# Kernel optimization log

Hardware: AMD Instinct MI355X
Metric: run time of the kernel (lower is better)

## Reference

```python
"""One inference step (prompt group + sample group, shared weights) of a 4-layer hybrid causal decoder trunk.

Layer i uses token mixer (i mod 2): even layers = chunked causal gMLP spatial gating (mixer A),
odd layers = multi-scale causal pooling mixer (mixer B). Every layer is followed by a gated
ConvFFN channel mixer (causal depthwise conv, width 3, on the gate branch). Pre-RMSNorm before
every sub-layer, plain residual adds, one final RMSNorm.

Inputs:
  x_prompt        (BATCH, SEQ, D_MODEL)            positions 0..SEQ-1
  x_sample        (DEC_BATCH, DEC_SEQ, D_MODEL)    positions PAST_LEN..PAST_LEN+DEC_SEQ-1
  state_pool      (N_B, DEC_BATCH, POOL_BUF, D_MODEL)  last 15 normed input rows of each pooling layer
  state_ffn_conv  (DEPTH, DEC_BATCH, CONV_W-1, D_FF)   last 2 gate up-projected rows of each ConvFFN
  weights (see setup_inputs)
Outputs (tuple):
  y_prompt            (BATCH, SEQ, D_MODEL)
  y_sample            (DEC_BATCH, DEC_SEQ, D_MODEL)
  gmlp_v_sample       (N_A, DEC_BATCH, DEC_SEQ, D_V)      normed v rows of the open chunk starting at PAST_LEN
  pool_prompt         (N_B, BATCH, POOL_BUF, D_MODEL)
  pool_sample         (N_B, DEC_BATCH, POOL_BUF, D_MODEL)
  ffn_conv_prompt     (DEPTH, BATCH, CONV_W-1, D_FF)
  ffn_conv_sample     (DEPTH, DEC_BATCH, CONV_W-1, D_FF)
"""
import jax, jax.numpy as jnp
from jax import lax

D_MODEL = 1024
BATCH = 8
SEQ = 2048
DEPTH = 4
DEC_BATCH = 128
DEC_SEQ = 4
PAST_LEN = 16384

EPS = 1e-6
N_A = (DEPTH + 1) // 2
N_B = DEPTH // 2
CHUNK = 128
D_V = 2 * D_MODEL
H_A = 8
HD_A = D_V // H_A
POOL_WINDOWS = (2, 4, 8, 16)
N_POOL_GROUPS = len(POOL_WINDOWS)
GD_B = D_MODEL // N_POOL_GROUPS
POOL_BUF = max(POOL_WINDOWS) - 1
D_FF = 2816
CONV_W = 3


def rmsnorm(x, g):
    xf = x.astype(jnp.float32)
    y = xf * lax.rsqrt(jnp.mean(xf * xf, axis=-1, keepdims=True) + EPS)
    return (y * g.astype(jnp.float32)).astype(x.dtype)


def gmlp_mixer(h, w_in, g_v, w_s, b_s, w_out):
    """Chunked causal spatial gating. h: (B,T,D); chunks start at position 0 of h (128-aligned)."""
    B, T, _ = h.shape
    z = jax.nn.gelu(jnp.einsum('btd,de->bte', h, w_in))
    u, v = jnp.split(z, 2, axis=-1)
    v = rmsnorm(v, g_v)
    n_chunks = -(-T // CHUNK)
    pad = n_chunks * CHUNK - T
    vp = jnp.pad(v, ((0, 0), (0, pad), (0, 0))).reshape(B, n_chunks, CHUNK, H_A, HD_A)
    mask = jnp.tril(jnp.ones((CHUNK, CHUNK), dtype=w_s.dtype))
    ws = w_s * mask[None]
    s = jnp.einsum('hij,bcjhe->bcihe', ws, vp) + jnp.transpose(b_s)[None, None, :, :, None]
    s = s.reshape(B, n_chunks * CHUNK, D_V)[:, :T]
    y = jnp.einsum('bte,ed->btd', u * s, w_out)
    return y, v


def pool_mixer(h, buf, start_pos, w_pool, scale):
    """Multi-scale trailing mean minus identity. h: (B,T,D); buf: (B,POOL_BUF,D) previous rows."""
    B, T, D = h.shape
    L = POOL_BUF
    hc = jnp.concatenate([buf.astype(h.dtype), h], axis=1).astype(jnp.float32)
    c = jnp.pad(jnp.cumsum(hc, axis=1), ((0, 0), (1, 0), (0, 0)))
    pos = start_pos + jnp.arange(T)
    end = c[:, L + 1:]
    means = []
    for g, w in enumerate(POOL_WINDOWS):
        sl = slice(g * GD_B, (g + 1) * GD_B)
        begin = c[:, L + 1 - w:L + 1 - w + T, sl]
        cnt = jnp.minimum(w, pos + 1).astype(jnp.float32)[None, :, None]
        means.append((end[..., sl] - begin) / cnt)
    mean = jnp.concatenate(means, axis=-1)
    p = (mean - hc[:, L:]).astype(h.dtype).reshape(B, T, N_POOL_GROUPS, GD_B)
    y = jnp.einsum('btgc,gce->btge', p, w_pool).reshape(B, T, D)
    return y * scale, hc[:, -L:].astype(h.dtype)


def conv_ffn(h, buf, w_gate, w_val, conv_w, conv_b, w_down):
    """Gated FFN with causal depthwise conv (width 3) on the gate branch before SiLU."""
    T = h.shape[1]
    a = jnp.einsum('btd,df->btf', h, w_gate)
    val = jnp.einsum('btd,df->btf', h, w_val)
    ac = jnp.concatenate([buf.astype(a.dtype), a], axis=1)
    conv = conv_b + conv_w[0] * ac[:, 0:T]
    for k in range(1, CONV_W):
        conv = conv + conv_w[k] * ac[:, k:k + T]
    y = jnp.einsum('btf,fd->btd', jax.nn.silu(conv) * val, w_down)
    return y, ac[:, -(CONV_W - 1):]


def trunk(x, start_pos, pool_bufs, conv_bufs, norm_mix, norm_ffn, norm_final,
          w_in_a, g_v_a, w_s_a, b_s_a, w_out_a, w_pool_b, scale_b,
          w_gate, w_val, conv_w, conv_b, w_down):
    v_rows, pool_new, conv_new = [], [], []
    for i in range(DEPTH):
        h = rmsnorm(x, norm_mix[i])
        j = i // 2
        if i % 2 == 0:
            y, v = gmlp_mixer(h, w_in_a[j], g_v_a[j], w_s_a[j], b_s_a[j], w_out_a[j])
            v_rows.append(v)
        else:
            y, pb = pool_mixer(h, pool_bufs[j], start_pos, w_pool_b[j], scale_b[j])
            pool_new.append(pb)
        x = x + y
        h = rmsnorm(x, norm_ffn[i])
        y, cb = conv_ffn(h, conv_bufs[i], w_gate[i], w_val[i], conv_w[i], conv_b[i], w_down[i])
        conv_new.append(cb)
        x = x + y
    return rmsnorm(x, norm_final), jnp.stack(v_rows), jnp.stack(pool_new), jnp.stack(conv_new)


def setup_inputs(seed: int = 0) -> dict:
    key = jax.random.key(seed)
    ks = jax.random.split(key, 20)
    f32 = jnp.float32
    nrm = lambda k, shape, s: jax.random.normal(k, shape, f32) * s
    return {
        "x_prompt": nrm(ks[0], (BATCH, SEQ, D_MODEL), 1.0),
        "x_sample": nrm(ks[1], (DEC_BATCH, DEC_SEQ, D_MODEL), 1.0),
        "state_pool": nrm(ks[2], (N_B, DEC_BATCH, POOL_BUF, D_MODEL), 1.0),
        "state_ffn_conv": nrm(ks[3], (DEPTH, DEC_BATCH, CONV_W - 1, D_FF), 0.5),
        "norm_mix": 1.0 + nrm(ks[4], (DEPTH, D_MODEL), 0.05),
        "norm_ffn": 1.0 + nrm(ks[5], (DEPTH, D_MODEL), 0.05),
        "norm_final": 1.0 + nrm(ks[6], (D_MODEL,), 0.05),
        "w_in_a": nrm(ks[7], (N_A, D_MODEL, 2 * D_V), D_MODEL ** -0.5),
        "g_v_a": 1.0 + nrm(ks[8], (N_A, D_V), 0.05),
        "w_s_a": nrm(ks[9], (N_A, H_A, CHUNK, CHUNK), CHUNK ** -0.5),
        "b_s_a": 1.0 + nrm(ks[10], (N_A, H_A, CHUNK), 0.05),
        "w_out_a": nrm(ks[11], (N_A, D_V, D_MODEL), D_V ** -0.5),
        "w_pool_b": nrm(ks[12], (N_B, N_POOL_GROUPS, GD_B, GD_B), GD_B ** -0.5),
        "scale_b": 1.0 + nrm(ks[13], (N_B, D_MODEL), 0.1),
        "w_gate": nrm(ks[14], (DEPTH, D_MODEL, D_FF), D_MODEL ** -0.5),
        "w_val": nrm(ks[15], (DEPTH, D_MODEL, D_FF), D_MODEL ** -0.5),
        "conv_w": nrm(ks[16], (DEPTH, CONV_W, D_FF), CONV_W ** -0.5),
        "conv_b": nrm(ks[17], (DEPTH, D_FF), 0.01),
        "w_down": nrm(ks[18], (DEPTH, D_FF, D_MODEL), D_FF ** -0.5),
    }


def reference(x_prompt, x_sample, state_pool, state_ffn_conv, norm_mix, norm_ffn, norm_final,
              w_in_a, g_v_a, w_s_a, b_s_a, w_out_a, w_pool_b, scale_b,
              w_gate, w_val, conv_w, conv_b, w_down):
    weights = (norm_mix, norm_ffn, norm_final, w_in_a, g_v_a, w_s_a, b_s_a, w_out_a,
               w_pool_b, scale_b, w_gate, w_val, conv_w, conv_b, w_down)
    pool0 = jnp.zeros((N_B, BATCH, POOL_BUF, D_MODEL), x_prompt.dtype)
    conv0 = jnp.zeros((DEPTH, BATCH, CONV_W - 1, D_FF), x_prompt.dtype)
    y_prompt, _, pool_prompt, ffn_conv_prompt = trunk(x_prompt, 0, pool0, conv0, *weights)
    y_sample, gmlp_v_sample, pool_sample, ffn_conv_sample = trunk(
        x_sample, PAST_LEN, state_pool, state_ffn_conv, *weights)
    return (y_prompt, y_sample, gmlp_v_sample, pool_prompt, pool_sample, ffn_conv_prompt, ffn_conv_sample)
```

## Files before the change

### kernel.hip

```cpp
#include <hip/hip_runtime.h>
#include <cstdio>
#include <cstdint>
namespace pg8 {
#define PG8_LAS __attribute__((address_space(3)))
typedef unsigned short bf16_t;
typedef short bf16x8 __attribute__((ext_vector_type(8)));
typedef float f32x4 __attribute__((ext_vector_type(4)));
typedef unsigned u32x4 __attribute__((ext_vector_type(4)));
constexpr int BM = 256, BK = 64, HALF = 128, HTB = HALF * BK * 2  , STAGE_BYTES = 8 * HTB, NXCD = 8, WGM = 8;

__host__ __device__ __forceinline__ int lds_byte(int r, int c) { const int st = (r >> 4) * 2 + (c >> 5), rr = r & 15, cc = c & 31, ob = rr * 64 + cc * 2; return st * 1024 + (ob ^ (((ob >> 9) & 1) << 5)); }
__host__ __device__ __forceinline__ void stage_rc(int b, int& R, int& C) { const int st = b / 1024, sb = b % 1024, swz = sb ^ (((sb >> 9) & 1) << 5); R = (st >> 1) * 16 + swz / 64; C = (st & 1) * 32 + (swz % 64) / 2; }
__host__ __device__ __forceinline__ int perm32(int rho) { const int n = rho >> 4, i = rho & 15; return 8 * (i >> 2) + 4 * n + (i & 3); }

struct Unit { int pm, pn; };
struct Gemm { const bf16_t* A; const bf16_t* Bt; int M, N, K; };

struct StaticOrder {
    int nM, nN, nwg, G, c;
    __host__ __device__ void init(int M, int N, int G_, int c_) { nM = M / BM; nN = N / BM; nwg = nM * nN; G = G_; c = c_; }
    __host__ __device__ bool next(int i, Unit& u) const {
        const long L = (long)i * G + c; if (L >= nwg) return false;
        int wgid = (int)L; { const int q = nwg / NXCD, r = nwg % NXCD, xcd = wgid % NXCD, off = wgid / NXCD; wgid = (xcd < r ? xcd * (q + 1) : r * (q + 1) + (xcd - r) * q) + off; }
        const int nig = WGM * nN, gid = wgid / nig, fm = gid * WGM, gsz = (nM - fm) < WGM ? (nM - fm) : WGM;
// ... 116 lines not shown
#undef PG8_LDA
#undef PG8_LDB
#undef PG8_MMA
#undef PG8_WAIT_V
#undef PG8_WAIT_L
#undef PG8_BAR
#undef PG8_SCHED
}
}

constexpr int DM = 1024, DV = 2048, DFF = 2816, NGV = 2 * DFF, NIN = 2 * DV;
constexpr int MP = 16384, MS = 512, MT = MP + MS;
constexpr int SEQ = 2048;
constexpr float EPS = 1e-6f;
constexpr int NWAVES = 8;
constexpr int NPHASE = 22;

constexpr size_t O_Y = 0, O_GV = 17301504, O_PP = 19398656, O_PS = 19644416, O_CP = 23576576, O_CS = 23756800, O_END = 26640384;

constexpr size_t MiB = 1u << 20;
constexpr size_t WS_CTL = 0, CTL_ZERO_BYTES = 65536;
constexpr size_t WS_RSS0 = 1 * MiB, WS_RSS1 = 3 * MiB;
constexpr size_t WS_VSS = 5 * MiB;
constexpr size_t WS_WIN = 8 * MiB, WS_WOUT = 24 * MiB, WS_WGV = 32 * MiB, WS_WDN = 76 * MiB, WS_WPL = 98 * MiB;
constexpr size_t WS_XB = 99 * MiB;
constexpr size_t WS_U = 132 * MiB, WS_V = 198 * MiB;
constexpr size_t WS_GT = WS_U;
constexpr size_t WS_TAIL = 224 * MiB, WS_HEAD = 230 * MiB;
constexpr size_t WS_XH = 244 * MiB;
constexpr size_t WS_WM = 264 * MiB;
constexpr size_t WS_END = 265 * MiB;

constexpr int LDS_BYTES = 155648;
constexpr int MISC_OFF = 155648 - 256;

#define GAS __attribute__((address_space(1)))
#define LAS __attribute__((address_space(3)))
// ... 5 lines not shown
typedef short bf16x8 __attribute__((ext_vector_type(8)));
typedef __bf16 bf16x2_t __attribute__((ext_vector_type(2)));
#define LDS_WAIT() asm volatile("s_waitcnt lgkmcnt(0)" ::: "memory")
#define VM_WAIT() asm volatile("s_waitcnt vmcnt(0)" ::: "memory")

__device__ __forceinline__ unsigned pk2(float lo, float hi) { f32x2 v = {lo, hi}; bf16x2_t b = __builtin_convertvector(v, bf16x2_t); return __builtin_bit_cast(unsigned, b); }
__device__ __forceinline__ float bf_lo(unsigned w) { return __builtin_bit_cast(float, w << 16); }
__device__ __forceinline__ float bf_hi(unsigned w) { return __builtin_bit_cast(float, w & 0xffff0000u); }
__device__ __forceinline__ float wave_sum(float v) {
#pragma unroll
    for (int o = 1; o < 64; o <<= 1) v += __shfl_xor(v, o);
    return v;
}
__device__ __forceinline__ float sum4(f32x4 a) { return (a.x + a.y) + (a.z + a.w); }
__device__ __forceinline__ float dot4(f32x4 a) { return (a.x * a.x + a.y * a.y) + (a.z * a.z + a.w * a.w); }
__device__ __forceinline__ float rowscale16(const float* rss, int row) {
    const f32x4 a = *(const f32x4*)(rss + (size_t)row * 4);
    return __builtin_amdgcn_rsqf(sum4(a) * (1.0f / 1024.0f) + EPS);
}
__device__ __forceinline__ float gelu_t(float x) {
    const float e = __builtin_amdgcn_exp2f(x * (-2.3022082f + -0.1029432f * x * x));
    return x * __builtin_amdgcn_rcpf(1.0f + e);
}
__device__ __forceinline__ float silu_f(float x) {
    const float e = __builtin_amdgcn_exp2f(x * -1.4426950409f);
    return x * __builtin_amdgcn_rcpf(1.0f + e);
}
template <int CTRL> __device__ __forceinline__ float dppf(float old, float src) {
    return __builtin_bit_cast(float, __builtin_amdgcn_update_dpp(__builtin_bit_cast(int, old), __builtin_bit_cast(int, src), CTRL, 0xf, 0xf, false));
}


struct EpiG1 {
    static constexpr bool PERM = true, AFTER_DRAIN = false;
    bf16* U; bf16* V; const float* rss; float* vss;
    __device__ __forceinline__ void operator()(const f32x4 (&acc)[2][2][4][2], const pg8::Unit& u, int wr, int wc, int fr, int fq) const {
        const bool isv = u.pn >= 8;
        bf16* base = isv ? V : U;
        const int col0 = (u.pn & 7) * 256 + wc * 32 + 8 * fq;
        float rrs[2][4];
#pragma unroll
        for (int ai = 0; ai < 2; ++ai)
#pragma unroll
            for (int m = 0; m < 4; ++m) rrs[ai][m] = rowscale16(rss, u.pm * 256 + ai * 128 + wr * 64 + m * 16 + fr);
#pragma unroll
        for (int ai = 0; ai < 2; ++ai)
#pragma unroll
            for (int m = 0; m < 4; ++m) {
                const int row = u.pm * 256 + ai * 128 + wr * 64 + m * 16 + fr;
                const float rr = rrs[ai][m];
                float ss = 0.f;
                bf16* rowp = base + (size_t)row * DV + col0;
#pragma unroll
                for (int bj = 0; bj < 2; ++bj) {
                    f32x4 v0 = acc[ai][bj][m][0] * rr, v1 = acc[ai][bj][m][1] * rr;
#pragma unroll
                    for (int j = 0; j < 4; ++j) { v0[j] = gelu_t(v0[j]); v1[j] = gelu_t(v1[j]); }
                    ss += dot4(v0) + dot4(v1);
                    v4u w; w.x = pk2(v0[0], v0[1]); w.y = pk2(v0[2], v0[3]); w.z = pk2(v1[0], v1[1]); w.w = pk2(v1[2], v1[3]);
                    *(v4u*)(rowp + bj * 128) = w;
                }
                if (isv) {
                    ss += __shfl_xor(ss, 16); ss += __shfl_xor(ss, 32);
                    if (fq == 0) vss[(size_t)row * 32 + (u.pn - 8) * 4 + wc] = ss;
                }
            }
    }
};

struct EpiRes {
    static constexpr bool PERM = true, AFTER_DRAIN = false;
    bf16* XB; float* rss_out; bf16* xh; int dry; LAS float* red;
    __device__ __forceinline__ void operator()(const f32x4 (&acc)[2][2][4][2], const pg8::Unit& u, int wr, int wc, int fr, int fq) const {
        if (dry) return;
        const int col0 = u.pn * 256 + wc * 32 + 8 * fq;
#pragma unroll
        for (int ai = 0; ai < 2; ++ai)
#pragma unroll
            for (int m = 0; m < 4; ++m) {
                const int row = u.pm * 256 + ai * 128 + wr * 64 + m * 16 + fr;
                bf16* br = XB + (size_t)row * DM + col0;
                float ss = 0.f;
                const bool hal = xh != nullptr && (row & 255) >= 241 && u.pm < 63;
                bf16* hr = xh + ((size_t)(u.pm + 1) * 15 + ((row & 255) - 241)) * DM + col0;
#pragma unroll
                for (int bj = 0; bj < 2; ++bj) {
                    const v4u xo = *(const v4u*)(br + bj * 128);
                    f32x4 x0 = {bf_lo(xo.x), bf_hi(xo.x), bf_lo(xo.y), bf_hi(xo.y)}, x1 = {bf_lo(xo.z), bf_hi(xo.z), bf_lo(xo.w), bf_hi(xo.w)};
                    x0 += acc[ai][bj][m][0]; x1 += acc[ai][bj][m][1];
                    ss += dot4(x0) + dot4(x1);
                    v4u w; w.x = pk2(x0[0], x0[1]); w.y = pk2(x0[2], x0[3]); w.z = pk2(x1[0], x1[1]); w.w = pk2(x1[2], x1[3]);
                    *(v4u*)(br + bj * 128) = w;
                    if (hal) *(v4u*)(hr + bj * 128) = w;
                }
                ss += __shfl_xor(ss, 16); ss += __shfl_xor(ss, 32);
                if (fq == 0) red[(ai * 128 + wr * 64 + m * 16 + fr) * 4 + wc] = ss;
            }
        LDS_WAIT(); __builtin_amdgcn_s_barrier(); asm volatile("" ::: "memory");
        const int t = (wr * 4 + wc) * 64 + fq * 16 + fr;
        if (t < 256) { const f32x4 v = *(const LAS f32x4*)(red + t * 4); rss_out[(size_t)(u.pm * 256 + t) * 4 + u.pn] = sum4(v); }
    }
};

struct EpiGate {
    static constexpr bool PERM = true, AFTER_DRAIN = false;
    unsigned char* ws; float* out; const float* rss; const float* cw; const float* cb; const float* state; int layer;
    __device__ __forceinline__ void operator()(const f32x4 (&acc)[2][2][4][2], const pg8::Unit& u, int wr, int wc, int fr, int fq) const {
        bf16* GT = (bf16*)(ws + WS_GT); float* tail = (float*)(ws + WS_TAIL); float* head = (float*)(ws + WS_HEAD);
        float* out_cp = out + O_CP + (size_t)layer * 8 * 2 * DFF; float* out_cs = out + O_CS + (size_t)layer * 128 * 2 * DFF;
        const int f0 = u.pn * 128 + wc * 32 + 8 * fq;
        f32x4 w0[2], w1[2], w2[2], bb[2];
#pragma unroll
        for (int n = 0; n < 2; ++n) { w0[n] = *(const f32x4*)(cw + f0 + 4 * n); w1[n] = *(const f32x4*)(cw + DFF + f0 + 4 * n); w2[n] = *(const f32x4*)(cw + 2 * DFF + f0 + 4 * n); bb[n] = *(const f32x4*)(cb + f0 + 4 * n); }
        const bool prompt = u.pm < 64;
#pragma unroll
        for (int ai = 0; ai < 2; ++ai) {
            float rrs[4];
#pragma unroll
            for (int m = 0; m < 4; ++m) rrs[m] = rowscale16(rss, u.pm * 256 + ai * 128 + wr * 64 + m * 16 + fr);
            f32x4 prev[2];
            prev[0] = (f32x4){0.f, 0.f, 0.f, 0.f}; prev[1] = prev[0];
#pragma unroll
            for (int m = 0; m < 4; ++m) {
                const int row = u.pm * 256 + ai * 128 + wr * 64 + m * 16 + fr;
                f32x4 a[2], v[2], g[2];
#pragma unroll
                for (int n = 0; n < 2; ++n) {
                    a[n] = acc[ai][0][m][n] * rrs[m]; v[n] = acc[ai][1][m][n] * rrs[m];
                    f32x4 a1, a2;
                    if (prompt) {
#pragma unroll
                        for (int k = 0; k < 4; ++k) {
                            const float t1 = dppf<0x121>(0.f, prev[n][k]), t2 = dppf<0x122>(0.f, prev[n][k]);
                            a1[k] = dppf<0x111>(t1, a[n][k]);
                            a2[k] = dppf<0x112>(t2, a[n][k]);
                        }
                    } else {
                        const int bs = (row - MP) >> 2, t = fr & 3;
                        const float* s0p = state + ((size_t)bs * 2 + 0) * DFF + f0 + 4 * n;
                        const f32x4 s0 = *(const f32x4*)s0p, s1 = *(const f32x4*)(s0p + DFF);
#pragma unroll
                        for (int k = 0; k < 4; ++k) {
                            const float x1 = dppf<0x111>(0.f, a[n][k]), x2 = dppf<0x112>(0.f, a[n][k]);
                            a1[k] = (t == 0) ? s1[k] : x1;
                            a2[k] = (t == 0) ? s0[k] : ((t == 1) ? s1[k] : x2);
                        }
                    }
                    const f32x4 cv = bb[n] + w0[n] * a2 + w1[n] * a1 + w2[n] * a[n];
#pragma unroll
                    for (int k = 0; k < 4; ++k) g[n][k] = silu_f(cv[k]) * v[n][k];
                    prev[n] = a[n];
                }
                v4u w; w.x = pk2(g[0][0], g[0][1]); w.y = pk2(g[0][2], g[0][3]); w.z = pk2(g[1][0], g[1][1]); w.w = pk2(g[1][2], g[1][3]);
                *(v4u*)(GT + (size_t)row * DFF + f0) = w;
                if (prompt) {
                    const int G = row >> 6;
                    if (m == 0 && fr < 2) { float* hp = head + ((size_t)G * 4 + fr) * DFF + f0; *(f32x4*)hp = a[0]; *(f32x4*)(hp + 4) = a[1]; *(f32x4*)(hp + 2 * DFF) = v[0]; *(f32x4*)(hp + 2 * DFF + 4) = v[1]; }
                    if (m == 3 && fr >= 14) {
                        float* tp = tail + ((size_t)G * 2 + (fr - 14)) * DFF + f0; *(f32x4*)tp = a[0]; *(f32x4*)(tp + 4) = a[1];
                        if ((row & (SEQ - 1)) >= SEQ - 2) { float* op = out_cp + ((size_t)(row >> 11) * 2 + (fr - 14)) * DFF + f0; *(f32x4*)op = a[0]; *(f32x4*)(op + 4) = a[1]; }
                    }
                } else {
                    const int t = fr & 3;
                    if (t >= 2) { float* op = out_cs + ((size_t)((row - MP) >> 2) * 2 + (t - 2)) * DFF + f0; *(f32x4*)op = a[0]; *(f32x4*)(op + 4) = a[1]; }
                }
            }
        }
    }
};
#define XB_TMO      128
#define XB_XCNT(j)  (256  + 64 * (j))
#define XB_XSUB(j)  (1280 + 64 * (j))
#define XB_XGEN(j)  (2304 + 64 * (j))
#define XB_TOP      3328
#define XB_TOPGEN   3392
#define XCD_BAR_WORDS 3456
#define XB_SPIN_CAP (1u << 18)

__device__ __forceinline__ unsigned xb_ld(unsigned* p)              { return __hip_atomic_load(p, __ATOMIC_RELAXED, __HIP_MEMORY_SCOPE_AGENT); }
__device__ __forceinline__ unsigned xb_add(unsigned* p, unsigned v) { return __hip_atomic_fetch_add(p, v, __ATOMIC_RELAXED, __HIP_MEMORY_SCOPE_AGENT); }
__device__ __forceinline__ unsigned xb_xcc_id() { return (unsigned)__builtin_amdgcn_s_getreg((3 << 11) | 20) & 0xFu; }
#define XB_SPIN(cond, bar) do { unsigned _sp = 0; while (cond) { __builtin_amdgcn_s_sleep(1); \
// ... 90 lines not shown
        r -= N_GV;
        if (r < N_DN) { const int i = r / 1408; r %= 1408; const int kb = r / 32, nb = r % 32;
            transpose_item(A.in[I_WDOWN] + (size_t)i * DFF * DM, DM, DFF, WDN + (size_t)i * DM * DFF, 32 * nb, nullptr, scr, kb, nb, lane); continue; }
        r -= N_DN;
        { const int jg = r / 32; r %= 32; const int kb = r / 8, nb = r % 8;
            transpose_item(A.in[I_WPOOL] + (size_t)jg * 65536, 256, 256, WPL + (size_t)jg * 65536, 32 * nb, nullptr, scr, kb, nb, lane); }
    }
    bf16* XB = (bf16*)(A.ws + WS_XB); float* rss0 = (float*)(A.ws + WS_RSS0);
    for (int m = gw; m < MT; m += NGW) {
        const float* src = m < MP ? A.in[I_XP] + (size_t)m * DM : A.in[I_XS] + (size_t)(m - MP) * DM;
        f32x4 v[4]; float ss[4];
#pragma unroll
        for (int j = 0; j < 4; ++j) { v[j] = *(const f32x4*)(src + 256 * j + 4 * lane); ss[j] = wave_sum(dot4(v[j])); }
#pragma unroll
        for (int j = 0; j < 4; ++j) { v2u w; w.x = pk2(v[j][0], v[j][1]); w.y = pk2(v[j][2], v[j][3]); *(v2u*)(XB + (size_t)m * DM + 256 * j + 4 * lane) = w; }
        if (lane == 0) *(f32x4*)(rss0 + (size_t)m * 4) = (f32x4){ss[0], ss[1], ss[2], ss[3]};
    }
    { const float* wsa = A.in[I_WS]; bf16* wm = (bf16*)(A.ws + WS_WM);
      for (int idx = blockIdx.x * 512 + tid; idx < 2 * 2 * 8 * 16384; idx += G * 512) { const int j = idx & 127, i = (idx >> 7) & 127, h = (idx >> 14) & 7, var = (idx >> 17) & 1, l = idx >> 18;
          const float* wh = wsa + ((size_t)l * 8 + h) * 16384; float w;
          if (var == 0) w = (j <= i) ? wh[i * 128 + j] : 0.f;
          else w = ((i >> 2) == (j >> 2) && (j & 3) <= (i & 3)) ? wh[(i & 3) * 128 + (j & 3)] : 0.f;
          wm[idx] = (bf16)(pk2(w, 0.f) & 0xffffu); } }
    { const f32x4* sp = (const f32x4*)A.in[I_SPOOL]; f32x4* op = (f32x4*)(A.out + O_PS);
      const size_t tot = (size_t)256 * 2816, stride = (size_t)G * 512;
      for (size_t i = (size_t)blockIdx.x * 512 + tid; i < tot; i += stride) { const size_t jb = i / 2816, r = i % 2816; op[jb * 3840 + r] = sp[jb * 3840 + 1024 + r]; } }
}

__device__ __forceinline__ unsigned vs_off(unsigned row, unsigned ch) { return 256u * row + 16u * (ch ^ (((row & 3u) << 2) | ((row >> 2) & 3u))); }
typedef short v4i16_t __attribute__((ext_vector_type(4)));
__device__ __forceinline__ void phase_spatial(const Args& A, LAS unsigned char* lds, int G, int jl, int dry) {
// ... 54 lines not shown
            v4u w; w.x = pk2(bf_lo(uu.x) * s0[0], bf_hi(uu.x) * s0[1]); w.y = pk2(bf_lo(uu.y) * s0[2], bf_hi(uu.y) * s0[3]);
            w.z = pk2(bf_lo(uu.z) * s1[0], bf_hi(uu.z) * s1[1]); w.w = pk2(bf_lo(uu.w) * s1[2], bf_hi(uu.w) * s1[3]);
            if (!dry) *(v4u*)up = w; }
        if (sample && !dry) {
            for (int idx = tid; idx < 4096; idx += 512) { const int j = idx >> 5, e8 = (idx & 31) * 8; const int ee = 256 * h + e8;
                const v4u v = *(const v4u*)(V + (size_t)(R0 + j) * DV + ee); const float rv = RV[j];
                const f32x4 ga = *(const f32x4*)(gv + ee), gb = *(const f32x4*)(gv + ee + 4);
                float* o = ogv + (size_t)(R0 - MP + j) * DV + ee;
                *(f32x4*)o = (f32x4){bf_lo(v.x) * rv * ga[0], bf_hi(v.x) * rv * ga[1], bf_lo(v.y) * rv * ga[2], bf_hi(v.y) * rv * ga[3]};
                *(f32x4*)(o + 4) = (f32x4){bf_lo(v.z) * rv * gb[0], bf_hi(v.z) * rv * gb[1], bf_lo(v.w) * rv * gb[2], bf_hi(v.w) * rv * gb[3]}; }
        }
        __syncthreads();
    }
}

__device__ __forceinline__ void phase_fixup(const Args& A, int G, int layer) {
    const float* tail = (const float*)(A.ws + WS_TAIL); const float* head = (const float*)(A.ws + WS_HEAD); bf16* GT = (bf16*)(A.ws + WS_GT);
    const float* cw = A.in[I_CW] + (size_t)layer * 3 * DFF; const float* cb = A.in[I_CB] + (size_t)layer * DFF;
    const int tot = 256 * 2 * 704;
    for (int idx = blockIdx.x * 512 + threadIdx.x; idx < tot; idx += G * 512) {
        const int Gr = idx / 1408, rem = idx % 1408, r = rem / 704, f = 4 * (rem % 704);
        if ((Gr & 31) == 0) continue;
        const f32x4 t0 = *(const f32x4*)(tail + ((size_t)(Gr - 1) * 2 + 0) * DFF + f), t1 = *(const f32x4*)(tail + ((size_t)(Gr - 1) * 2 + 1) * DFF + f);
        const f32x4 h0 = *(const f32x4*)(head + ((size_t)Gr * 4 + 0) * DFF + f), h1 = *(const f32x4*)(head + ((size_t)Gr * 4 + 1) * DFF + f);
        const f32x4 vv = *(const f32x4*)(head + ((size_t)Gr * 4 + 2 + r) * DFF + f);
        const f32x4 w0 = *(const f32x4*)(cw + f), w1 = *(const f32x4*)(cw + DFF + f), w2 = *(const f32x4*)(cw + 2 * DFF + f), bb = *(const f32x4*)(cb + f);
        const f32x4 cv = r == 0 ? bb + w0 * t0 + w1 * t1 + w2 * h0 : bb + w0 * t1 + w1 * h0 + w2 * h1;
        v2u w; w.x = pk2(silu_f(cv[0]) * vv[0], silu_f(cv[1]) * vv[1]); w.y = pk2(silu_f(cv[2]) * vv[2], silu_f(cv[3]) * vv[3]);
        *(v2u*)(GT + (size_t)(64 * Gr + r) * DFF + f) = w;
    }
}

__device__ __forceinline__ void phase_pool(const Args& A, LAS unsigned char* lds, int G, int layer, const float* rss_in, float* rss_out, int dry) {
    int tid_ = threadIdx.x; asm volatile("" : "+v"(tid_)); const int tid = tid_, lane = tid & 63, wave = __builtin_amdgcn_readfirstlane(tid >> 6), fr = lane & 15, fq = lane >> 4;
    const int jl = layer >> 1;
    LAS bf16* P = (LAS bf16*)lds;
    LAS float* RR = (LAS float*)(lds + 143616);
    LAS float* RED = (LAS float*)(lds + 143616 + 1280);
    bf16* XB = (bf16*)(A.ws + WS_XB); const bf16* XH = (const bf16*)(A.ws + WS_XH);
    const float* gain = A.in[I_NMIX] + (size_t)layer * DM; const float* scale = A.in[I_SCALE] + (size_t)jl * DM;
    const float* spool = A.in[I_SPOOL] + (size_t)jl * 128 * 15 * DM;
    float* opp = A.out + O_PP + (size_t)jl * 8 * 15 * DM; float* ops = A.out + O_PS + (size_t)jl * 128 * 15 * DM;
    for (int item = blockIdx.x; item < 256; item += G) {
        const int slot = item >> 2, g = item & 3, W = 2 << g, R0 = 256 * slot;
        const bool seq_start = (slot & 7) == 0, seq_end = (slot & 7) == 7;
        const bf16* wp = (const bf16*)(A.ws + WS_WPL) + ((size_t)jl * 4 + g) * 65536;
        bf16x8 bfr[2][8];
#pragma unroll
        for (int cb = 0; cb < 2; ++cb)
#pragma unroll
            for (int ks = 0; ks < 8; ++ks) bfr[cb][ks] = *(const bf16x8*)(wp + (size_t)(32 * wave + 8 * (fr >> 2) + 4 * cb + (fr & 3)) * 256 + 32 * ks + 8 * fq);
        if (tid < 279) { float v;
            if (tid < 271) { const int local = tid - 15; v = (local >= 0 || !seq_start) ? rowscale16(rss_in, R0 + local) : 0.f; }
            else v = rowscale16(rss_in, MP + 8 * slot + (tid - 271));
            RR[tid] = v; }
        __syncthreads();
        const int ch = 256 * g + 4 * lane;
        const f32x4 gain4 = *(const f32x4*)(gain + ch);
        const float invW = 1.0f / (float)W;
        {
            const int r0 = 32 * wave;
            const bf16* xc = XB + (size_t)R0 * DM + ch; const bf16* xhc = XH + (size_t)slot * 15 * DM + ch;
#define LDX4(p) ({ const v2u q_ = *(const v2u*)(p); (f32x4){bf_lo(q_.x), bf_hi(q_.x), bf_lo(q_.y), bf_hi(q_.y)}; })
#define HROW(local) (((local) >= 0 ? LDX4(xc + (ptrdiff_t)(local) * DM) : (seq_start ? (f32x4){0.f, 0.f, 0.f, 0.f} : LDX4(xhc + (ptrdiff_t)((local) + 15) * DM))) * RR[(local) + 15] * gain4)
            f32x4 s = {0.f, 0.f, 0.f, 0.f};
            for (int rr = r0 - (W - 1); rr < r0; ++rr) s += HROW(rr);
#pragma unroll 8
            for (int rr = r0; rr < r0 + 32; ++rr) {
                const f32x4 a = HROW(rr); s += a;
// ... 33 lines not shown
                acc1 = __builtin_amdgcn_mfma_f32_16x16x32_bf16(bfr[1][ks], afr, acc1, 0, 0, 0); }
            const int lrow = 16 * rb + fr; const bool valid = lrow < 264;
            const int grow = lrow < 256 ? R0 + lrow : (valid ? MP + 8 * slot + (lrow - 256) : 0);
            bf16* xp = XB + (size_t)grow * DM + ce;
            const v4u xo = *(const v4u*)xp;
            f32x4 x0 = {bf_lo(xo.x), bf_hi(xo.x), bf_lo(xo.y), bf_hi(xo.y)}, x1 = {bf_lo(xo.z), bf_hi(xo.z), bf_lo(xo.w), bf_hi(xo.w)};
            x0 += acc0 * sc0; x1 += acc1 * sc1;
            float ss = dot4(x0) + dot4(x1);
            ss += __shfl_xor(ss, 16); ss += __shfl_xor(ss, 32);
            if (valid && !dry) { v4u w; w.x = pk2(x0[0], x0[1]); w.y = pk2(x0[2], x0[3]); w.z = pk2(x1[0], x1[1]); w.w = pk2(x1[2], x1[3]); *(v4u*)xp = w; }
            if (fq == 0) RED[lrow * 8 + wave] = ss;
        }
        __syncthreads();
        if (tid < 264 && !dry) { const int grow = tid < 256 ? R0 + tid : MP + 8 * slot + (tid - 256);
            const LAS f32x4* rp = (const LAS f32x4*)(RED + tid * 8); const float s = sum4(rp[0]) + sum4(rp[1]);
            rss_out[(size_t)grow * 4 + g] = s; }
        __syncthreads();
    }
}

__device__ __forceinline__ void phase_final(const Args& A, int G) {
    int tid_ = threadIdx.x; asm volatile("" : "+v"(tid_)); const int tid = tid_, lane = tid & 63, wave = __builtin_amdgcn_readfirstlane(tid >> 6);
    float* Y = A.out + O_Y; const bf16* XB = (const bf16*)(A.ws + WS_XB); const float* gf = A.in[I_NFIN];
    for (int m = blockIdx.x * NWAVES + wave; m < MT; m += G * NWAVES) {
        f32x4 v[4]; float s = 0.f;
#pragma unroll
        for (int j = 0; j < 2; ++j) { const v4u q = *(const v4u*)(XB + (size_t)m * DM + 512 * j + 8 * lane);
            v[2 * j] = (f32x4){bf_lo(q.x), bf_hi(q.x), bf_lo(q.y), bf_hi(q.y)}; v[2 * j + 1] = (f32x4){bf_lo(q.z), bf_hi(q.z), bf_lo(q.w), bf_hi(q.w)};
            s += dot4(v[2 * j]) + dot4(v[2 * j + 1]); }
        const float rr = __builtin_amdgcn_rsqf(wave_sum(s) * (1.0f / 1024.0f) + EPS);
#pragma unroll
// ... 1 lines not shown
            *(f32x4*)yp = v[2 * j] * rr * *(const f32x4*)gp; *(f32x4*)(yp + 4) = v[2 * j + 1] * rr * *(const f32x4*)(gp + 4); }
    }
}

enum { T_PRO = 0, T_G1, T_SP, T_G3, T_G5, T_FX, T_G6, T_PL, T_FIN };
#ifndef PHASE_MASK
#define PHASE_MASK 255
#endif
#ifndef PROBE_TYPE
#define PROBE_TYPE -1
#endif
#ifndef N_LAUNCH_SPLIT
#define N_LAUNCH_SPLIT 0
#endif

__global__ void __launch_bounds__(NWAVES * 64, 2) fwd_kernel(Args args) {
    extern __shared__ __attribute__((aligned(16))) unsigned char lds_raw[];
    LAS unsigned char* lds = (LAS unsigned char*)lds_raw;
    volatile LAS unsigned* MISC = (volatile LAS unsigned*)(lds + MISC_OFF);
    const int tid = threadIdx.x, G = gridDim.x;
    if (tid < 64) MISC[tid] = 0u;
    __syncthreads();
    unsigned* barw = (unsigned*)(args.ws + WS_CTL) + 1024;
    XcdBarrier bar; bar.bar = barw; bar.x = 0; bar.st = nullptr;
    if (args.use_bar) bar = xcd_barrier_post(barw, MISC + 8);

#pragma nounroll
    for (int ph = args.ph_lo; ph < args.ph_hi; ++ph) {
        bf16* XB = (bf16*)(args.ws + WS_XB);
        float* rss0 = (float*)(args.ws + WS_RSS0); float* rss1 = (float*)(args.ws + WS_RSS1);
        bf16* U = (bf16*)(args.ws + WS_U); bf16* V = (bf16*)(args.ws + WS_V); bf16* GT = (bf16*)(args.ws + WS_GT);
        int type, layer;
        if (ph == 0) { type = T_PRO; layer = 0; }
        else if (ph == NPHASE - 1) { type = T_FIN; layer = 0; }
        else { const int q = ph - 1, lp = q / 10, r = q % 10;
            if (r < 6) { layer = 2 * lp; type = T_G1 + r; }
            else { layer = 2 * lp + 1; type = r == 6 ? T_PL : (r == 7 ? T_G5 : (r == 8 ? T_FX : T_G6)); } }
        const int jl = layer >> 1;
        const int nrep = (type == PROBE_TYPE) ? 2 : 1;
        for (int rep = 0; rep < nrep; ++rep) {
        const int dry = rep + 1 < nrep;
        if (type == T_PRO && (PHASE_MASK & 1)) phase_prologue(args, lds, G);
        else if (type == T_G1 && (PHASE_MASK & 2)) {
            pg8::Gemm g{XB, (const bf16*)(args.ws + WS_WIN) + (size_t)jl * NIN * DM, MT, NIN, DM}; pg8::StaticOrder S; S.init(MT, NIN, G, (int)blockIdx.x);
            EpiG1 E{U, V, rss0, (float*)(args.ws + WS_VSS)};
            pg8::gemm_phase<EpiG1, pg8::StaticOrder, true, true>(lds, g, S, E);
        }
        else if (type == T_SP && (PHASE_MASK & 4)) phase_spatial(args, lds, G, jl, dry);
        else if ((type == T_G3 || type == T_G6) && (PHASE_MASK & 8)) {
            const bool g3 = type == T_G3;
            pg8::Gemm g{g3 ? U : GT, g3 ? (const bf16*)(args.ws + WS_WOUT) + (size_t)jl * DM * DV : (const bf16*)(args.ws + WS_WDN) + (size_t)layer * DM * DFF, MT, DM, g3 ? DV : DFF};
            pg8::StaticOrder S; S.init(MT, DM, G, (int)blockIdx.x);
            EpiRes E{XB, g3 ? rss1 : rss0, (!g3 && (layer & 1) == 0) ? (bf16*)(args.ws + WS_XH) : nullptr, dry, (LAS float*)(lds + 131072)};
            pg8::gemm_phase<EpiRes, pg8::StaticOrder, true, true>(lds, g, S, E);
        }
        else if (type == T_G5 && (PHASE_MASK & 16)) {
            pg8::Gemm g{XB, (const bf16*)(args.ws + WS_WGV) + (size_t)layer * NGV * DM, MT, NGV, DM}; pg8::StaticOrder S; S.init(MT, NGV, G, (int)blockIdx.x);
            EpiGate E{args.ws, args.out, rss1, args.in[I_CW] + (size_t)layer * 3 * DFF, args.in[I_CB] + (size_t)layer * DFF, args.in[I_SCONV] + (size_t)layer * 128 * 2 * DFF, layer};
            pg8::gemm_phase<EpiGate, pg8::StaticOrder, true, true>(lds, g, S, E);
        }
        else if (type == T_FX && (PHASE_MASK & 32)) phase_fixup(args, G, layer);
        else if (type == T_PL && (PHASE_MASK & 64)) phase_pool(args, lds, G, layer, rss0, rss1, dry);
        else if (PHASE_MASK & 128) phase_final(args, G);
        }
        if (ph + 1 < args.ph_hi) { xcd_barrier(bar);
#ifdef PROBE_BAR2
            xcd_barrier(bar);
#endif
        }
    }
}

extern "C" void kernel_launch(void* const* d_in, const int* in_sizes, int n_in, void* d_out, int out_size, void* d_ws, size_t ws_size, hipStream_t stream) {
    static int grid = 0;
    if (grid == 0) {
        if (n_in != 19 || (size_t)out_size != O_END || ws_size < WS_END) { fprintf(stderr, "kernel_launch: unexpected shapes: n_in %d out %d ws %zu (need %zu); nothing launched\n", n_in, out_size, ws_size, (size_t)WS_END); grid = -1; return; }
        int dev = 0, cus = 0, per_cu = 0;
        if (hipGetDevice(&dev) != hipSuccess || hipDeviceGetAttribute(&cus, hipDeviceAttributeMultiprocessorCount, dev) != hipSuccess) { grid = -1; return; }
        if (hipFuncSetAttribute((const void*)fwd_kernel, hipFuncAttributeMaxDynamicSharedMemorySize, LDS_BYTES) != hipSuccess) { fprintf(stderr, "kernel_launch: hipFuncSetAttribute failed\n"); grid = -1; return; }
        if (hipOccupancyMaxActiveBlocksPerMultiprocessor(&per_cu, (const void*)fwd_kernel, NWAVES * 64, LDS_BYTES) != hipSuccess || per_cu < 1) { fprintf(stderr, "kernel_launch: occupancy query says %d blocks per CU\n", per_cu); (void)hipGetLastError(); grid = -1; return; }
// ... 17 lines not shown
```

Measured before the change: 2.220 ms.

## Fold ConvFFN fixup into down-proj phase and split sample rows into split-K GEMM

Cuts the phase count from 22 to 18. The separate ConvFFN boundary fixup phase now runs per tile at the start of the down-projection phase, and the post-mixer GEMMs are merged into the phase schedule. The residual GEMMs now cover only prompt rows with the large tile engine, while the 512 sample rows go through a new small split-K MFMA routine that writes per-column-block sum-of-squares into a separate row-scale layout. It also prefetches residual inputs in the epilogue and reloads kernel args from the kernarg segment each phase to lower register pressure. The aim is fewer grid-wide barriers and less padded-tile waste, at the cost of an extra serial sample GEMM step inside each residual phase.

```diff
diff --git a/kernel.hip b/kernel.hip
--- a/kernel.hip
+++ b/kernel.hip
@@ -154,13 +154,13 @@
 constexpr int SEQ = 2048;
 constexpr float EPS = 1e-6f;
 constexpr int NWAVES = 8;
-constexpr int NPHASE = 22;
+constexpr int NPHASE = 18;
 
 constexpr size_t O_Y = 0, O_GV = 17301504, O_PP = 19398656, O_PS = 19644416, O_CP = 23576576, O_CS = 23756800, O_END = 26640384;
 
 constexpr size_t MiB = 1u << 20;
 constexpr size_t WS_CTL = 0, CTL_ZERO_BYTES = 65536;
-constexpr size_t WS_RSS0 = 1 * MiB, WS_RSS1 = 3 * MiB;
+constexpr size_t WS_RSS0 = 1 * MiB, WS_RSS1 = 3 * MiB, RSSS_OFF = MiB / 2;
 constexpr size_t WS_VSS = 5 * MiB;
 constexpr size_t WS_WIN = 8 * MiB, WS_WOUT = 24 * MiB, WS_WGV = 32 * MiB, WS_WDN = 76 * MiB, WS_WPL = 98 * MiB;
 constexpr size_t WS_XB = 99 * MiB;
@@ -196,9 +196,12 @@
 }
 __device__ __forceinline__ float sum4(f32x4 a) { return (a.x + a.y) + (a.z + a.w); }
 __device__ __forceinline__ float dot4(f32x4 a) { return (a.x * a.x + a.y * a.y) + (a.z * a.z + a.w * a.w); }
-__device__ __forceinline__ float rowscale16(const float* rss, int row) {
-    const f32x4 a = *(const f32x4*)(rss + (size_t)row * 4);
-    return __builtin_amdgcn_rsqf(sum4(a) * (1.0f / 1024.0f) + EPS);
+template <bool PROMPT> __device__ __forceinline__ float rowscale(const float* rss, int row) {
+    float s;
+    if (PROMPT) s = sum4(*(const f32x4*)(rss + (size_t)row * 4));
+    else { const f32x4* p = (const f32x4*)(rss + RSSS_OFF / 4 + (size_t)(row - MP) * 16); s = (sum4(p[0]) + sum4(p[1])) + (sum4(p[2]) + sum4(p[3]));
+           asm volatile("" : "+v"(s) :: "memory"); }
+    return __builtin_amdgcn_rsqf(s * (1.0f / 1024.0f) + EPS);
 }
 __device__ __forceinline__ float gelu_t(float x) {
     const float e = __builtin_amdgcn_exp2f(x * (-2.3022082f + -0.1029432f * x * x));
@@ -220,17 +223,20 @@
         const bool isv = u.pn >= 8;
         bf16* base = isv ? V : U;
         const int col0 = (u.pn & 7) * 256 + wc * 32 + 8 * fq;
-        float rrs[2][4];
-#pragma unroll
-        for (int ai = 0; ai < 2; ++ai)
-#pragma unroll
-            for (int m = 0; m < 4; ++m) rrs[ai][m] = rowscale16(rss, u.pm * 256 + ai * 128 + wr * 64 + m * 16 + fr);
-#pragma unroll
-        for (int ai = 0; ai < 2; ++ai)
+#pragma unroll
+        for (int ai = 0; ai < 2; ++ai) {
+            float rrs[4];
+            if (u.pm < 64) {
+#pragma unroll
+                for (int m = 0; m < 4; ++m) rrs[m] = rowscale<true>(rss, u.pm * 256 + ai * 128 + wr * 64 + m * 16 + fr);
+            } else {
+#pragma unroll
+                for (int m = 0; m < 4; ++m) rrs[m] = rowscale<false>(rss, u.pm * 256 + ai * 128 + wr * 64 + m * 16 + fr);
+            }
 #pragma unroll
             for (int m = 0; m < 4; ++m) {
                 const int row = u.pm * 256 + ai * 128 + wr * 64 + m * 16 + fr;
-                const float rr = rrs[ai][m];
+                const float rr = rrs[m];
                 float ss = 0.f;
                 bf16* rowp = base + (size_t)row * DV + col0;
 #pragma unroll
@@ -247,6 +253,7 @@
                     if (fq == 0) vss[(size_t)row * 32 + (u.pn - 8) * 4 + wc] = ss;
                 }
             }
+        }
     }
 };
 
@@ -256,19 +263,25 @@
     __device__ __forceinline__ void operator()(const f32x4 (&acc)[2][2][4][2], const pg8::Unit& u, int wr, int wc, int fr, int fq) const {
         if (dry) return;
         const int col0 = u.pn * 256 + wc * 32 + 8 * fq;
-#pragma unroll
-        for (int ai = 0; ai < 2; ++ai)
+        bf16* base = XB + (size_t)(u.pm * 256 + wr * 64 + fr) * DM + col0;
+#pragma unroll
+        for (int ai = 0; ai < 2; ++ai) {
+            v4u xo[4][2];
+#pragma unroll
+            for (int m = 0; m < 4; ++m)
+#pragma unroll
+                for (int bj = 0; bj < 2; ++bj) xo[m][bj] = *(const v4u*)(base + (size_t)(ai * 128 + m * 16) * DM + bj * 128);
 #pragma unroll
             for (int m = 0; m < 4; ++m) {
                 const int row = u.pm * 256 + ai * 128 + wr * 64 + m * 16 + fr;
-                bf16* br = XB + (size_t)row * DM + col0;
+                bf16* br = base + (size_t)(ai * 128 + m * 16) * DM;
                 float ss = 0.f;
                 const bool hal = xh != nullptr && (row & 255) >= 241 && u.pm < 63;
                 bf16* hr = xh + ((size_t)(u.pm + 1) * 15 + ((row & 255) - 241)) * DM + col0;
 #pragma unroll
                 for (int bj = 0; bj < 2; ++bj) {
-                    const v4u xo = *(const v4u*)(br + bj * 128);
-                    f32x4 x0 = {bf_lo(xo.x), bf_hi(xo.x), bf_lo(xo.y), bf_hi(xo.y)}, x1 = {bf_lo(xo.z), bf_hi(xo.z), bf_lo(xo.w), bf_hi(xo.w)};
+                    const v4u q = xo[m][bj];
+                    f32x4 x0 = {bf_lo(q.x), bf_hi(q.x), bf_lo(q.y), bf_hi(q.y)}, x1 = {bf_lo(q.z), bf_hi(q.z), bf_lo(q.w), bf_hi(q.w)};
                     x0 += acc[ai][bj][m][0]; x1 += acc[ai][bj][m][1];
                     ss += dot4(x0) + dot4(x1);
                     v4u w; w.x = pk2(x0[0], x0[1]); w.y = pk2(x0[2], x0[3]); w.z = pk2(x1[0], x1[1]); w.w = pk2(x1[2], x1[3]);
@@ -278,6 +291,7 @@
                 ss += __shfl_xor(ss, 16); ss += __shfl_xor(ss, 32);
                 if (fq == 0) red[(ai * 128 + wr * 64 + m * 16 + fr) * 4 + wc] = ss;
             }
+        }
         LDS_WAIT(); __builtin_amdgcn_s_barrier(); asm volatile("" ::: "memory");
         const int t = (wr * 4 + wc) * 64 + fq * 16 + fr;
         if (t < 256) { const f32x4 v = *(const LAS f32x4*)(red + t * 4); rss_out[(size_t)(u.pm * 256 + t) * 4 + u.pn] = sum4(v); }
@@ -287,19 +301,19 @@
 struct EpiGate {
     static constexpr bool PERM = true, AFTER_DRAIN = false;
     unsigned char* ws; float* out; const float* rss; const float* cw; const float* cb; const float* state; int layer;
-    __device__ __forceinline__ void operator()(const f32x4 (&acc)[2][2][4][2], const pg8::Unit& u, int wr, int wc, int fr, int fq) const {
+    template <bool PROMPT>
+    __device__ __forceinline__ void body(const f32x4 (&acc)[2][2][4][2], const pg8::Unit& u, int wr, int wc, int fr, int fq) const {
         bf16* GT = (bf16*)(ws + WS_GT); float* tail = (float*)(ws + WS_TAIL); float* head = (float*)(ws + WS_HEAD);
         float* out_cp = out + O_CP + (size_t)layer * 8 * 2 * DFF; float* out_cs = out + O_CS + (size_t)layer * 128 * 2 * DFF;
         const int f0 = u.pn * 128 + wc * 32 + 8 * fq;
         f32x4 w0[2], w1[2], w2[2], bb[2];
 #pragma unroll
         for (int n = 0; n < 2; ++n) { w0[n] = *(const f32x4*)(cw + f0 + 4 * n); w1[n] = *(const f32x4*)(cw + DFF + f0 + 4 * n); w2[n] = *(const f32x4*)(cw + 2 * DFF + f0 + 4 * n); bb[n] = *(const f32x4*)(cb + f0 + 4 * n); }
-        const bool prompt = u.pm < 64;
 #pragma unroll
         for (int ai = 0; ai < 2; ++ai) {
             float rrs[4];
 #pragma unroll
-            for (int m = 0; m < 4; ++m) rrs[m] = rowscale16(rss, u.pm * 256 + ai * 128 + wr * 64 + m * 16 + fr);
+            for (int m = 0; m < 4; ++m) rrs[m] = rowscale<PROMPT>(rss, u.pm * 256 + ai * 128 + wr * 64 + m * 16 + fr);
             f32x4 prev[2];
             prev[0] = (f32x4){0.f, 0.f, 0.f, 0.f}; prev[1] = prev[0];
 #pragma unroll
@@ -310,7 +324,7 @@
                 for (int n = 0; n < 2; ++n) {
                     a[n] = acc[ai][0][m][n] * rrs[m]; v[n] = acc[ai][1][m][n] * rrs[m];
                     f32x4 a1, a2;
-                    if (prompt) {
+                    if (PROMPT) {
 #pragma unroll
                         for (int k = 0; k < 4; ++k) {
                             const float t1 = dppf<0x121>(0.f, prev[n][k]), t2 = dppf<0x122>(0.f, prev[n][k]);
@@ -335,7 +349,7 @@
                 }
                 v4u w; w.x = pk2(g[0][0], g[0][1]); w.y = pk2(g[0][2], g[0][3]); w.z = pk2(g[1][0], g[1][1]); w.w = pk2(g[1][2], g[1][3]);
                 *(v4u*)(GT + (size_t)row * DFF + f0) = w;
-                if (prompt) {
+                if (PROMPT) {
                     const int G = row >> 6;
                     if (m == 0 && fr < 2) { float* hp = head + ((size_t)G * 4 + fr) * DFF + f0; *(f32x4*)hp = a[0]; *(f32x4*)(hp + 4) = a[1]; *(f32x4*)(hp + 2 * DFF) = v[0]; *(f32x4*)(hp + 2 * DFF + 4) = v[1]; }
                     if (m == 3 && fr >= 14) {
@@ -348,6 +362,9 @@
                 }
             }
         }
+    }
+    __device__ __forceinline__ void operator()(const f32x4 (&acc)[2][2][4][2], const pg8::Unit& u, int wr, int wc, int fr, int fq) const {
+        if (u.pm < 64) body<true>(acc, u, wr, wc, fr, fq); else body<false>(acc, u, wr, wc, fr, fq);
     }
 };
 #define XB_TMO      128
@@ -468,7 +485,8 @@
         for (int j = 0; j < 4; ++j) { v[j] = *(const f32x4*)(src + 256 * j + 4 * lane); ss[j] = wave_sum(dot4(v[j])); }
 #pragma unroll
         for (int j = 0; j < 4; ++j) { v2u w; w.x = pk2(v[j][0], v[j][1]); w.y = pk2(v[j][2], v[j][3]); *(v2u*)(XB + (size_t)m * DM + 256 * j + 4 * lane) = w; }
-        if (lane == 0) *(f32x4*)(rss0 + (size_t)m * 4) = (f32x4){ss[0], ss[1], ss[2], ss[3]};
+        if (m < MP) { if (lane == 0) *(f32x4*)(rss0 + (size_t)m * 4) = (f32x4){ss[0], ss[1], ss[2], ss[3]}; }
+        else if (lane < 16) { const int q = lane >> 2; const float sv = q == 0 ? ss[0] : (q == 1 ? ss[1] : (q == 2 ? ss[2] : ss[3])); rss0[RSSS_OFF / 4 + (size_t)(m - MP) * 16 + lane] = (lane & 3) == 0 ? sv : 0.f; }
     }
     { const float* wsa = A.in[I_WS]; bf16* wm = (bf16*)(A.ws + WS_WM);
       for (int idx = blockIdx.x * 512 + tid; idx < 2 * 2 * 8 * 16384; idx += G * 512) { const int j = idx & 127, i = (idx >> 7) & 127, h = (idx >> 14) & 7, var = (idx >> 17) & 1, l = idx >> 18;
@@ -553,12 +571,11 @@
     }
 }
 
-__device__ __forceinline__ void phase_fixup(const Args& A, int G, int layer) {
+__device__ __forceinline__ void fixup_tile(const Args& A, int pm, int layer) {
     const float* tail = (const float*)(A.ws + WS_TAIL); const float* head = (const float*)(A.ws + WS_HEAD); bf16* GT = (bf16*)(A.ws + WS_GT);
     const float* cw = A.in[I_CW] + (size_t)layer * 3 * DFF; const float* cb = A.in[I_CB] + (size_t)layer * DFF;
-    const int tot = 256 * 2 * 704;
-    for (int idx = blockIdx.x * 512 + threadIdx.x; idx < tot; idx += G * 512) {
-        const int Gr = idx / 1408, rem = idx % 1408, r = rem / 704, f = 4 * (rem % 704);
+    for (int idx = threadIdx.x; idx < 4 * 2 * 704; idx += 512) {
+        const int Gr = 4 * pm + idx / 1408, rem = idx % 1408, r = rem / 704, f = 4 * (rem % 704);
         if ((Gr & 31) == 0) continue;
         const f32x4 t0 = *(const f32x4*)(tail + ((size_t)(Gr - 1) * 2 + 0) * DFF + f), t1 = *(const f32x4*)(tail + ((size_t)(Gr - 1) * 2 + 1) * DFF + f);
         const f32x4 h0 = *(const f32x4*)(head + ((size_t)Gr * 4 + 0) * DFF + f), h1 = *(const f32x4*)(head + ((size_t)Gr * 4 + 1) * DFF + f);
@@ -567,6 +584,49 @@
         const f32x4 cv = r == 0 ? bb + w0 * t0 + w1 * t1 + w2 * h0 : bb + w0 * t1 + w1 * h0 + w2 * h1;
         v2u w; w.x = pk2(silu_f(cv[0]) * vv[0], silu_f(cv[1]) * vv[1]); w.y = pk2(silu_f(cv[2]) * vv[2], silu_f(cv[3]) * vv[3]);
         *(v2u*)(GT + (size_t)(64 * Gr + r) * DFF + f) = w;
+    }
+}
+
+__device__ __forceinline__ void sample_res_gemm(LAS unsigned char* lds, const bf16* Amat, const bf16* Bt, int K, bf16* XB, float* rss_out, int sdry) {
+    int tid_ = threadIdx.x; asm volatile("" : "+v"(tid_)); const int tid = tid_, lane = tid & 63, wave = __builtin_amdgcn_readfirstlane(tid >> 6), fr = lane & 15, fq = lane >> 4;
+    LAS f32x4* red = (LAS f32x4*)lds;
+    LAS float* r2 = (LAS float*)(lds + 65536);
+    for (int item = blockIdx.x; item < 256; item += gridDim.x) {
+        const int sr = item >> 4, sc = item & 15, kw = K >> 3, nks = kw >> 5;
+        const bf16* ap = Amat + (size_t)(MP + 32 * sr + fr) * K + wave * kw + 8 * fq;
+        const bf16* bp = Bt + (size_t)(64 * sc + fr) * K + wave * kw + 8 * fq;
+        f32x4 acc[2][4];
+#pragma unroll
+        for (int rb = 0; rb < 2; ++rb)
+#pragma unroll
+            for (int cb = 0; cb < 4; ++cb) acc[rb][cb] = (f32x4){0.f, 0.f, 0.f, 0.f};
+#pragma unroll 4
+        for (int ks = 0; ks < nks; ++ks) {
+            const bf16x8 a0 = *(const bf16x8*)(ap + 32 * ks), a1 = *(const bf16x8*)(ap + (size_t)16 * K + 32 * ks);
+            bf16x8 b[4];
+#pragma unroll
+            for (int cb = 0; cb < 4; ++cb) b[cb] = *(const bf16x8*)(bp + (size_t)(16 * cb) * K + 32 * ks);
+#pragma unroll
+            for (int cb = 0; cb < 4; ++cb) { acc[0][cb] = __builtin_amdgcn_mfma_f32_16x16x32_bf16(b[cb], a0, acc[0][cb], 0, 0, 0);
+                                             acc[1][cb] = __builtin_amdgcn_mfma_f32_16x16x32_bf16(b[cb], a1, acc[1][cb], 0, 0, 0); }
+        }
+#pragma unroll
+        for (int rb = 0; rb < 2; ++rb)
+#pragma unroll
+            for (int cb = 0; cb < 4; ++cb) red[(wave * 8 + rb * 4 + cb) * 64 + lane] = acc[rb][cb];
+        __syncthreads();
+        f32x4 s = red[wave * 64 + lane];
+#pragma unroll
+        for (int w = 1; w < 8; ++w) s += red[(w * 8 + wave) * 64 + lane];
+        const int rb = wave >> 2, cb = wave & 3, row = MP + 32 * sr + 16 * rb + fr, col = 64 * sc + 16 * cb + 4 * fq;
+        bf16* xp = XB + (size_t)row * DM + col; const v2u xo = *(const v2u*)xp;
+        const f32x4 x = (f32x4){bf_lo(xo.x), bf_hi(xo.x), bf_lo(xo.y), bf_hi(xo.y)} + s;
+        v2u w; w.x = pk2(x[0], x[1]); w.y = pk2(x[2], x[3]); if (!sdry) *(v2u*)xp = w;
+        float ss = dot4(x); ss += __shfl_xor(ss, 16); ss += __shfl_xor(ss, 32);
+        if (fq == 0) r2[(16 * rb + fr) * 4 + cb] = ss;
+        __syncthreads();
+        if (tid < 32 && !sdry) rss_out[RSSS_OFF / 4 + (size_t)(32 * sr + tid) * 16 + sc] = sum4(*(const LAS f32x4*)(r2 + tid * 4));
+        __syncthreads();
     }
 }
 
@@ -590,8 +650,8 @@
 #pragma unroll
             for (int ks = 0; ks < 8; ++ks) bfr[cb][ks] = *(const bf16x8*)(wp + (size_t)(32 * wave + 8 * (fr >> 2) + 4 * cb + (fr & 3)) * 256 + 32 * ks + 8 * fq);
         if (tid < 279) { float v;
-            if (tid < 271) { const int local = tid - 15; v = (local >= 0 || !seq_start) ? rowscale16(rss_in, R0 + local) : 0.f; }
-            else v = rowscale16(rss_in, MP + 8 * slot + (tid - 271));
+            if (tid < 271) { const int local = tid - 15; v = (local >= 0 || !seq_start) ? rowscale<true>(rss_in, R0 + local) : 0.f; }
+            else v = rowscale<false>(rss_in, MP + 8 * slot + (tid - 271));
             RR[tid] = v; }
         __syncthreads();
         const int ch = 256 * g + 4 * lane;
@@ -655,7 +715,8 @@
         __syncthreads();
         if (tid < 264 && !dry) { const int grow = tid < 256 ? R0 + tid : MP + 8 * slot + (tid - 256);
             const LAS f32x4* rp = (const LAS f32x4*)(RED + tid * 8); const float s = sum4(rp[0]) + sum4(rp[1]);
-            rss_out[(size_t)grow * 4 + g] = s; }
+            if (tid < 256) rss_out[(size_t)grow * 4 + g] = s;
+            else *(f32x4*)(rss_out + RSSS_OFF / 4 + (size_t)(grow - MP) * 16 + 4 * g) = (f32x4){s, 0.f, 0.f, 0.f}; }
         __syncthreads();
     }
 }
@@ -687,6 +748,12 @@
 #define N_LAUNCH_SPLIT 0
 #endif
 
+typedef const Args __attribute__((address_space(4))) KArgs;
+__device__ __forceinline__ Args load_args(KArgs* kp) { Args A;
+#pragma unroll
+    for (int i = 0; i < 19; ++i) A.in[i] = kp->in[i];
+    A.out = kp->out; A.ws = kp->ws; A.ph_lo = 0; A.ph_hi = 0; A.use_bar = 0; A.pad = 0; return A; }
+
 __global__ void __launch_bounds__(NWAVES * 64, 2) fwd_kernel(Args args) {
     extern __shared__ __attribute__((aligned(16))) unsigned char lds_raw[];
     LAS unsigned char* lds = (LAS unsigned char*)lds_raw;
@@ -698,45 +765,52 @@
     XcdBarrier bar; bar.bar = barw; bar.x = 0; bar.st = nullptr;
     if (args.use_bar) bar = xcd_barrier_post(barw, MISC + 8);
 
+    const int ph_lo = args.ph_lo, ph_hi = args.ph_hi;
 #pragma nounroll
-    for (int ph = args.ph_lo; ph < args.ph_hi; ++ph) {
-        bf16* XB = (bf16*)(args.ws + WS_XB);
-        float* rss0 = (float*)(args.ws + WS_RSS0); float* rss1 = (float*)(args.ws + WS_RSS1);
-        bf16* U = (bf16*)(args.ws + WS_U); bf16* V = (bf16*)(args.ws + WS_V); bf16* GT = (bf16*)(args.ws + WS_GT);
+    for (int ph = ph_lo; ph < ph_hi; ++ph) {
+        KArgs* kp = (KArgs*)__builtin_amdgcn_kernarg_segment_ptr(); asm volatile("" : "+s"(kp));
         int type, layer;
         if (ph == 0) { type = T_PRO; layer = 0; }
         else if (ph == NPHASE - 1) { type = T_FIN; layer = 0; }
-        else { const int q = ph - 1, lp = q / 10, r = q % 10;
-            if (r < 6) { layer = 2 * lp; type = T_G1 + r; }
-            else { layer = 2 * lp + 1; type = r == 6 ? T_PL : (r == 7 ? T_G5 : (r == 8 ? T_FX : T_G6)); } }
+        else { const int q = ph - 1, lp = q >> 3, r = q & 7;
+            if (r < 5) { layer = 2 * lp; type = r == 0 ? T_G1 : (r == 1 ? T_SP : (r == 2 ? T_G3 : (r == 3 ? T_G5 : T_G6))); }
+            else { layer = 2 * lp + 1; type = r == 5 ? T_PL : (r == 6 ? T_G5 : T_G6); } }
         const int jl = layer >> 1;
         const int nrep = (type == PROBE_TYPE) ? 2 : 1;
         for (int rep = 0; rep < nrep; ++rep) {
         const int dry = rep + 1 < nrep;
-        if (type == T_PRO && (PHASE_MASK & 1)) phase_prologue(args, lds, G);
+        if (type == T_PRO && (PHASE_MASK & 1)) { const Args A = load_args(kp); phase_prologue(A, lds, G); }
         else if (type == T_G1 && (PHASE_MASK & 2)) {
-            pg8::Gemm g{XB, (const bf16*)(args.ws + WS_WIN) + (size_t)jl * NIN * DM, MT, NIN, DM}; pg8::StaticOrder S; S.init(MT, NIN, G, (int)blockIdx.x);
-            EpiG1 E{U, V, rss0, (float*)(args.ws + WS_VSS)};
+            unsigned char* ws = kp->ws;
+            pg8::Gemm g{(const bf16*)(ws + WS_XB), (const bf16*)(ws + WS_WIN) + (size_t)jl * NIN * DM, MT, NIN, DM}; pg8::StaticOrder S; S.init(MT, NIN, G, (int)blockIdx.x);
+            EpiG1 E{(bf16*)(ws + WS_U), (bf16*)(ws + WS_V), (const float*)(ws + WS_RSS0), (float*)(ws + WS_VSS)};
             pg8::gemm_phase<EpiG1, pg8::StaticOrder, true, true>(lds, g, S, E);
         }
-        else if (type == T_SP && (PHASE_MASK & 4)) phase_spatial(args, lds, G, jl, dry);
+        else if (type == T_SP && (PHASE_MASK & 4)) { const Args A = load_args(kp); phase_spatial(A, lds, G, jl, dry); }
         else if ((type == T_G3 || type == T_G6) && (PHASE_MASK & 8)) {
             const bool g3 = type == T_G3;
-            pg8::Gemm g{g3 ? U : GT, g3 ? (const bf16*)(args.ws + WS_WOUT) + (size_t)jl * DM * DV : (const bf16*)(args.ws + WS_WDN) + (size_t)layer * DM * DFF, MT, DM, g3 ? DV : DFF};
-            pg8::StaticOrder S; S.init(MT, DM, G, (int)blockIdx.x);
-            EpiRes E{XB, g3 ? rss1 : rss0, (!g3 && (layer & 1) == 0) ? (bf16*)(args.ws + WS_XH) : nullptr, dry, (LAS float*)(lds + 131072)};
+            unsigned char* ws = kp->ws;
+            bf16* XB = (bf16*)(ws + WS_XB); float* rss_o = (float*)(ws + (g3 ? WS_RSS1 : WS_RSS0));
+            pg8::Gemm g{(const bf16*)(ws + WS_U)  , g3 ? (const bf16*)(ws + WS_WOUT) + (size_t)jl * DM * DV : (const bf16*)(ws + WS_WDN) + (size_t)layer * DM * DFF, MP, DM, g3 ? DV : DFF};
+            pg8::StaticOrder S; S.init(MP, DM, G, (int)blockIdx.x);
+            if (!g3) { const Args A = load_args(kp); pg8::Unit fu; for (int ui = 0; S.next(ui, fu); ++ui) fixup_tile(A, fu.pm, layer); VM_WAIT(); __syncthreads(); }
+            EpiRes E{XB, rss_o, (!g3 && (layer & 1) == 0) ? (bf16*)(ws + WS_XH) : nullptr, dry, (LAS float*)(lds + 131072)};
             pg8::gemm_phase<EpiRes, pg8::StaticOrder, true, true>(lds, g, S, E);
+#ifdef PROBE_MINI
+            if (!dry) sample_res_gemm(lds, g.A, g.Bt, g.K, XB, rss_o, 1);
+#endif
+            if (!dry) sample_res_gemm(lds, g.A, g.Bt, g.K, XB, rss_o, 0);
         }
         else if (type == T_G5 && (PHASE_MASK & 16)) {
-            pg8::Gemm g{XB, (const bf16*)(args.ws + WS_WGV) + (size_t)layer * NGV * DM, MT, NGV, DM}; pg8::StaticOrder S; S.init(MT, NGV, G, (int)blockIdx.x);
-            EpiGate E{args.ws, args.out, rss1, args.in[I_CW] + (size_t)layer * 3 * DFF, args.in[I_CB] + (size_t)layer * DFF, args.in[I_SCONV] + (size_t)layer * 128 * 2 * DFF, layer};
+            unsigned char* ws = kp->ws;
+            pg8::Gemm g{(const bf16*)(ws + WS_XB), (const bf16*)(ws + WS_WGV) + (size_t)layer * NGV * DM, MT, NGV, DM}; pg8::StaticOrder S; S.init(MT, NGV, G, (int)blockIdx.x);
+            EpiGate E{ws, kp->out, (const float*)(ws + WS_RSS1), kp->in[I_CW] + (size_t)layer * 3 * DFF, kp->in[I_CB] + (size_t)layer * DFF, kp->in[I_SCONV] + (size_t)layer * 128 * 2 * DFF, layer};
             pg8::gemm_phase<EpiGate, pg8::StaticOrder, true, true>(lds, g, S, E);
         }
-        else if (type == T_FX && (PHASE_MASK & 32)) phase_fixup(args, G, layer);
-        else if (type == T_PL && (PHASE_MASK & 64)) phase_pool(args, lds, G, layer, rss0, rss1, dry);
-        else if (PHASE_MASK & 128) phase_final(args, G);
-        }
-        if (ph + 1 < args.ph_hi) { xcd_barrier(bar);
+        else if (type == T_PL && (PHASE_MASK & 64)) { const Args A = load_args(kp); phase_pool(A, lds, G, layer, (const float*)(A.ws + WS_RSS0), (float*)(A.ws + WS_RSS1), dry); }
+        else if (PHASE_MASK & 128) { const Args A = load_args(kp); phase_final(A, G); }
+        }
+        if (ph + 1 < ph_hi) { xcd_barrier(bar);
 #ifdef PROBE_BAR2
             xcd_barrier(bar);
 #endif
```

Result: faster. 2.033 ms (-8.4%).
